# Kernel tuning notes

Measured on AMD Instinct MI355X. Metric: run time of the kernel, lower is better.

Reference implementation:

```python
"""Hybrid diffusion / flow-matching backbone: DEPTH layers over latent tokens with a context prefix.

Each layer (shared by context and latent tokens; context modulated by c_ctx, latent by c):
  h += 1/2 * gate1 * SwiGLU(adaLN(RMSNorm(h)))                       (macaron half-step FFN)
  h += gate2 * W_out [ DiffAttn | ShortGatedConv | MultiScalePool ]   (parallel head groups)
  h += 1/2 * gate3 * SwiGLU(adaLN(RMSNorm(h)))                       (macaron half-step FFN)
Inputs:  x (BATCH, SEQ, D_MODEL), c (BATCH, D_MODEL), ctx (BATCH, CTX_LEN, D_MODEL), c_ctx (D_MODEL,)
Output:  latent stream (BATCH, SEQ, D_MODEL)
"""
import math
import jax, jax.numpy as jnp
from jax import lax
import numpy as np

D_MODEL = 1024
BATCH = 16
SEQ = 2048
DEPTH = 4

GRID_W = 64
CTX_LEN = 256
ATTN_HEADS = 4
ATTN_HEAD_DIM = 64
ATTN_V_DIM = 2 * ATTN_HEAD_DIM
ATTN_WIDTH = ATTN_HEADS * ATTN_V_DIM
CONV_WIDTH = D_MODEL // 4
CONV_K = 3
POOL_WIDTH = D_MODEL // 4
POOL_WINDOWS = (2, 4, 8, 16)
POOL_GROUPS = len(POOL_WINDOWS)
POOL_GROUP_DIM = POOL_WIDTH // POOL_GROUPS
MIX_WIDTH = ATTN_WIDTH + CONV_WIDTH + POOL_WIDTH
D_FF = 2816
ROPE_BASE = 10000.0
Q_BLOCK = 128
N_MOD = 9
EPS = 1e-6
COL_SIZES = (ATTN_WIDTH, ATTN_WIDTH, ATTN_WIDTH, CONV_WIDTH, CONV_WIDTH, CONV_WIDTH, POOL_WIDTH)
COL_SPLITS = tuple(int(v) for v in np.cumsum(COL_SIZES)[:-1])
IN_COLS = sum(COL_SIZES)


def _rms(x, w):
    x32 = x.astype(jnp.float32)
    y = x32 * lax.rsqrt(jnp.mean(x32 * x32, axis=-1, keepdims=True) + EPS)
    return (y * w.astype(jnp.float32)).astype(x.dtype)


def _modulate(x, shift, scale):
    return x * (1 + scale[:, None, :]) + shift[:, None, :]


def _swiglu(x, w_gu, w_down):
    g, u = jnp.split(x @ w_gu, 2, axis=-1)
    return (jax.nn.silu(g) * u) @ w_down


def _axial_rope_tables(n_tokens):
    rows = n_tokens // GRID_W
    row = jnp.repeat(jnp.arange(rows), GRID_W).astype(jnp.float32)
    col = jnp.tile(jnp.arange(GRID_W), rows).astype(jnp.float32)
    nfreq = ATTN_HEAD_DIM // 4
    inv = ROPE_BASE ** (-jnp.arange(nfreq, dtype=jnp.float32) / nfreq)
    ang = jnp.stack([row[:, None] * inv, col[:, None] * inv], axis=1)
    return jnp.cos(ang), jnp.sin(ang)


def _apply_rope(x, cos, sin):
    xs = x.reshape(x.shape[:-1] + (2, 2, -1))
    x1, x2 = xs[..., 0, :], xs[..., 1, :]
    c = cos[None, :, None, None].astype(x.dtype)
    s = sin[None, :, None, None].astype(x.dtype)
    out = jnp.stack([x1 * c - x2 * s, x1 * s + x2 * c], axis=-2)
    return out.reshape(x.shape)


def _diff_attn(q, k, v, lam):
    s = jnp.einsum('bqhid,bkhid->bhiqk', q, k, preferred_element_type=jnp.float32)
    p = jax.nn.softmax(s * (ATTN_HEAD_DIM ** -0.5), axis=-1)
    a = p[:, :, 0] - lam * p[:, :, 1]
    return jnp.einsum('bhqk,bkhe->bqhe', a.astype(v.dtype), v)


def _diff_attn_blocked(q, k, v, lam):
    B, S = q.shape[:2]
    nb = S // Q_BLOCK
    qb = q.reshape((B, nb, Q_BLOCK) + q.shape[2:]).transpose(1, 0, 2, 3, 4, 5)
    out = lax.map(lambda qq: _diff_attn(qq, k, v, lam), qb)
    return out.transpose(1, 0, 2, 3, 4).reshape(B, S, ATTN_HEADS, ATTN_V_DIM)


def _attn_post(o, subln_w, lam_init):
    B, L = o.shape[:2]
    return (_rms(o, subln_w) * (1.0 - lam_init)).reshape(B, L, ATTN_WIDTH)


def _gated_conv(b, cg, xin, w):
    u = cg * xin
    L = u.shape[1]
    up = jnp.pad(u, ((0, 0), (1, 1), (0, 0)))
    return b * (up[:, :L] * w[0] + up[:, 1:L + 1] * w[1] + up[:, 2:] * w[2])


def _multiscale_pool(u, w_grp, scale):
    B, L, _ = u.shape
    ug = u.reshape(B, L, POOL_GROUPS, POOL_GROUP_DIM).astype(jnp.float32)
    csum = jnp.pad(jnp.cumsum(ug, axis=1), ((0, 0), (1, 0), (0, 0), (0, 0)))
    t = jnp.arange(L)
    outs = []
    for g, win in enumerate(POOL_WINDOWS):
        lo = jnp.clip(t - win // 2, 0, L)
        hi = jnp.clip(t + win // 2, 0, L)
        ssum = csum[:, hi, g] - csum[:, lo, g]
        cnt = (hi - lo).astype(jnp.float32)[None, :, None]
        outs.append(ssum / cnt - ug[:, :, g])
    pooled = jnp.stack(outs, axis=2).astype(u.dtype)
    y = jnp.einsum('blgc,gcd->blgd', pooled, w_grp).reshape(B, L, POOL_WIDTH)
    return y * scale


def _hybrid_mixer(u, uc, ctx_out, w_in, w_out, q_norm_w, k_norm_w, lam, lam_init,
                  subln_w, conv_w, pool_w, pool_scale, cos, sin):
    B, S, _ = u.shape
    Lc = uc.shape[1]
    H, dh = ATTN_HEADS, ATTN_HEAD_DIM
    if ctx_out:
        qc, kc, vc, cbc, ccc, cxc, puc = jnp.split(uc @ w_in, COL_SPLITS, axis=-1)
    else:
        kc, vc = jnp.split(uc @ w_in[:, ATTN_WIDTH:3 * ATTN_WIDTH], 2, axis=-1)
    kc = _rms(kc.reshape(B, Lc, H, 2, dh), k_norm_w)
    vc = vc.reshape(B, Lc, H, ATTN_V_DIM)
    q, k, v, cb, cc, cx, pu = jnp.split(u @ w_in, COL_SPLITS, axis=-1)
    q = _apply_rope(_rms(q.reshape(B, S, H, 2, dh), q_norm_w), cos, sin)
    k = _apply_rope(_rms(k.reshape(B, S, H, 2, dh), k_norm_w), cos, sin)
    k_all = jnp.concatenate([k, kc], axis=1)
    v_all = jnp.concatenate([v.reshape(B, S, H, ATTN_V_DIM), vc], axis=1)
    attn = _diff_attn_blocked(q, k_all, v_all, lam)
    y = jnp.concatenate([_attn_post(attn, subln_w, lam_init),
                         _gated_conv(cb, cc, cx, conv_w),
                         _multiscale_pool(pu, pool_w, pool_scale)], axis=-1) @ w_out
    if not ctx_out:
        return y, None
    qc = _rms(qc.reshape(B, Lc, H, 2, dh), q_norm_w)
    attn_c = _diff_attn(qc, kc, vc, lam)
    yc = jnp.concatenate([_attn_post(attn_c, subln_w, lam_init),
                          _gated_conv(cbc, ccc, cxc, conv_w),
                          _multiscale_pool(puc, pool_w, pool_scale)], axis=-1) @ w_out
    return y, yc


def setup_inputs(seed: int = 0) -> dict:
    key = jax.random.key(seed)
    ks = jax.random.split(key, 20)

    def n(k, shape, s):
        return jax.random.normal(k, shape, jnp.float32) * s

    return {
        "x": n(ks[0], (BATCH, SEQ, D_MODEL), 1.0),
        "c": n(ks[1], (BATCH, D_MODEL), 1.0),
        "ctx": n(ks[2], (BATCH, CTX_LEN, D_MODEL), 1.0),
        "c_ctx": n(ks[3], (D_MODEL,), 1.0),
        "norm_w": 1.0 + n(ks[4], (DEPTH, 3, D_MODEL), 0.1),
        "w_mod": n(ks[5], (DEPTH, D_MODEL, N_MOD * D_MODEL), 0.5 * D_MODEL ** -0.5),
        "b_mod": n(ks[6], (DEPTH, N_MOD * D_MODEL), 0.02),
        "ffn1_w_gu": n(ks[7], (DEPTH, D_MODEL, 2 * D_FF), D_MODEL ** -0.5),
        "ffn1_w_down": n(ks[8], (DEPTH, D_FF, D_MODEL), D_FF ** -0.5),
        "ffn2_w_gu": n(ks[9], (DEPTH, D_MODEL, 2 * D_FF), D_MODEL ** -0.5),
        "ffn2_w_down": n(ks[10], (DEPTH, D_FF, D_MODEL), D_FF ** -0.5),
        "w_in": n(ks[11], (DEPTH, D_MODEL, IN_COLS), D_MODEL ** -0.5),
        "w_out": n(ks[12], (DEPTH, MIX_WIDTH, D_MODEL), MIX_WIDTH ** -0.5),
        "q_norm_w": 1.0 + n(ks[13], (DEPTH, ATTN_HEAD_DIM), 0.1),
        "k_norm_w": 1.0 + n(ks[14], (DEPTH, ATTN_HEAD_DIM), 0.1),
        "lambda_qk": n(ks[15], (DEPTH, 4, ATTN_HEAD_DIM), 0.1),
        "subln_w": 1.0 + n(ks[16], (DEPTH, ATTN_V_DIM), 0.1),
        "conv_w": n(ks[17], (DEPTH, CONV_K, CONV_WIDTH), CONV_K ** -0.5),
        "pool_w": n(ks[18], (DEPTH, POOL_GROUPS, POOL_GROUP_DIM, POOL_GROUP_DIM), POOL_GROUP_DIM ** -0.5),
        "pool_scale": 1.0 + n(ks[19], (DEPTH, POOL_WIDTH), 0.1),
    }


def reference(x, c, ctx, c_ctx, norm_w, w_mod, b_mod, ffn1_w_gu, ffn1_w_down,
              ffn2_w_gu, ffn2_w_down, w_in, w_out, q_norm_w, k_norm_w, lambda_qk,
              subln_w, conv_w, pool_w, pool_scale):
    B, S, _ = x.shape
    cos, sin = _axial_rope_tables(S)
    silu_c = jax.nn.silu(c)
    silu_cc = jax.nn.silu(c_ctx)[None]
    h, hc = x, ctx
    for l in range(DEPTH):
        ctx_out = l < DEPTH - 1
        lam_init = 0.8 - 0.6 * math.exp(-0.3 * l)
        mod = (silu_c @ w_mod[l] + b_mod[l]).reshape(B, N_MOD, D_MODEL)
        mod_c = (silu_cc @ w_mod[l] + b_mod[l]).reshape(1, N_MOD, D_MODEL)
        m = [mod[:, i] for i in range(N_MOD)]
        mc = [mod_c[:, i] for i in range(N_MOD)]
        h = h + 0.5 * m[2][:, None] * _swiglu(_modulate(_rms(h, norm_w[l, 0]), m[0], m[1]),
                                              ffn1_w_gu[l], ffn1_w_down[l])
        hc = hc + 0.5 * mc[2][:, None] * _swiglu(_modulate(_rms(hc, norm_w[l, 0]), mc[0], mc[1]),
                                                 ffn1_w_gu[l], ffn1_w_down[l])
        lq = lambda_qk[l].astype(jnp.float32)
        lam = jnp.exp(jnp.sum(lq[0] * lq[1])) - jnp.exp(jnp.sum(lq[2] * lq[3])) + lam_init
        u = _modulate(_rms(h, norm_w[l, 1]), m[3], m[4])
        uc = _modulate(_rms(hc, norm_w[l, 1]), mc[3], mc[4])
        y, yc = _hybrid_mixer(u, uc, ctx_out, w_in[l], w_out[l], q_norm_w[l], k_norm_w[l],
                              lam, lam_init, subln_w[l], conv_w[l], pool_w[l], pool_scale[l],
                              cos, sin)
        h = h + m[5][:, None] * y
        h = h + 0.5 * m[8][:, None] * _swiglu(_modulate(_rms(h, norm_w[l, 2]), m[6], m[7]),
                                              ffn2_w_gu[l], ffn2_w_down[l])
        if ctx_out:
            hc = hc + mc[5][:, None] * yc
            hc = hc + 0.5 * mc[8][:, None] * _swiglu(_modulate(_rms(hc, norm_w[l, 2]), mc[6], mc[7]),
                                                     ffn2_w_gu[l], ffn2_w_down[l])
    return h
```

## Files before the change

### kernel.hip

```cpp
#include <hip/hip_runtime.h>
#include <hip/hip_cooperative_groups.h>
#include <cstdio>
namespace cg = cooperative_groups;

#define LAS __attribute__((address_space(3)))
typedef unsigned short bf16_t;
typedef short bf16x8 __attribute__((ext_vector_type(8)));
typedef float f32x4 __attribute__((ext_vector_type(4)));
typedef float f32x16 __attribute__((ext_vector_type(16)));
typedef unsigned u32x4 __attribute__((ext_vector_type(4)));
typedef unsigned u32x2 __attribute__((ext_vector_type(2)));

constexpr int D = 1024, NB = 16, SEQ = 2048, LCTX = 256, NLAT = NB * SEQ, NCTX = NB * LCTX, NROWS = NLAT + NCTX;
constexpr int DFF = 2816, NGU = 2 * DFF, INC = 2560, NKEYS = SEQ + LCTX, DEPTH = 4, NMODC = 9 * D;
constexpr int LDS_BYTES = 131072 + 8192;
constexpr float LOG2E = 1.4426950408889634f;

constexpr size_t OFF_WGU = 0;
constexpr size_t OFF_WDN = OFF_WGU + (size_t)8 * NGU * D * 2;
constexpr size_t OFF_WIN = OFF_WDN + (size_t)8 * D * DFF * 2;
constexpr size_t OFF_WOUT = OFF_WIN + (size_t)4 * INC * D * 2;
constexpr size_t OFF_MOD = OFF_WOUT + (size_t)4 * D * D * 2;
constexpr size_t OFF_ROPE = OFF_MOD + (size_t)4 * 17 * NMODC * 4;
constexpr size_t OFF_HC = OFF_ROPE + 8192;
constexpr size_t OFF_A = OFF_HC + (size_t)NCTX * D * 4;
constexpr size_t OFF_HID = OFF_A + (size_t)NROWS * D * 2;
constexpr size_t OFF_Q = OFF_HID;
constexpr size_t OFF_KB = OFF_Q + (size_t)NROWS * 512 * 2;
constexpr size_t OFF_VT = OFF_KB + (size_t)NROWS * 512 * 2;
constexpr size_t OFF_EW = OFF_VT + (size_t)NROWS * 512 * 2;
constexpr size_t WS_END = OFF_HID + (size_t)NROWS * DFF * 2;
static_assert(OFF_EW + (size_t)NROWS * 1024 * 2 <= WS_END, "alias region");

struct Params {
    const float *x, *c, *ctx, *c_ctx, *norm_w, *w_mod, *b_mod, *w_gu1, *w_dn1, *w_gu2, *w_dn2, *w_in, *w_out, *q_norm_w, *k_norm_w, *lambda_qk, *subln_w, *conv_w, *pool_w, *pool_scale;
    float* out; unsigned char* ws;
};

typedef const Params __attribute__((address_space(4)))* KArgP;
__device__ __forceinline__ KArgP kargs() { KArgP q = (KArgP)__builtin_amdgcn_kernarg_segment_ptr(); asm volatile("" : "+s"(q)); return q; }
__device__ __forceinline__ unsigned cvt_pk_bf16(float lo, float hi) { unsigned r; asm volatile("v_cvt_pk_bf16_f32 %0, %1, %2" : "=v"(r) : "v"(lo), "v"(hi)); return r; }
__device__ __forceinline__ int fresh_tid() { int t = threadIdx.x; asm volatile("" : "+v"(t)); return t; }
__device__ __forceinline__ float bf_lo(unsigned w) { return __uint_as_float(w << 16); }
__device__ __forceinline__ float bf_hi(unsigned w) { return __uint_as_float(w & 0xffff0000u); }
__device__ __forceinline__ float shx(float v, int mask, int lane) { return __int_as_float(__builtin_amdgcn_ds_bpermute((lane ^ mask) << 2, __float_as_int(v))); }
__device__ __forceinline__ float wave_sum(float v, int lane) {
#pragma unroll
    for (int o = 32; o >= 1; o >>= 1) v += shx(v, o, lane);
    return v;
}
__device__ __forceinline__ float wave_max(float v, int lane) {
#pragma unroll
    for (int o = 32; o >= 1; o >>= 1) v = fmaxf(v, shx(v, o, lane));
    return v;
}

constexpr int BM = 256, BK = 64, HALF = 128, HTB = HALF * BK * 2;
__device__ __forceinline__ int lds_byte(int r, int c) { const int st = (r >> 4) * 2 + (c >> 5), rr = r & 15, cc = c & 31, ob = rr * 64 + cc * 2; return st * 1024 + (ob ^ (((ob >> 9) & 1) << 5)); }
__device__ __forceinline__ void stage_rc(int b, int& R, int& C) { const int st = b / 1024, sb = b % 1024, swz = sb ^ (((sb >> 9) & 1) << 5); R = (st >> 1) * 16 + swz / 64; C = (st & 1) * 32 + (swz % 64) / 2; }

struct GUnit { int pm, pn, kind; const char* a; const char* b; };

__device__ __forceinline__ void tile_of(int L, int nM, int nN, int& pm, int& pn) {
    const int nwg = nM * nN; int wgid = L;
    { const int q = nwg / 8, r = nwg % 8, xcd = wgid % 8, off = wgid / 8; wgid = (xcd < r ? xcd * (q + 1) : r * (q + 1) + (xcd - r) * q) + off; }
    const int nig = 8 * nN, gid = wgid / nig, fm = gid * 8, gsz = (nM - fm) < 8 ? (nM - fm) : 8;
    pm = fm + ((wgid % nig) % gsz); pn = (wgid % nig) / gsz;
}

struct Sched1 {
    int nM, nN, G, c; const char* A; const char* Bt; size_t tstep;
    __device__ __forceinline__ bool next(int i, GUnit& u) const {
        const int L = i * G + c; if (L >= nM * nN) return false;
        tile_of(L, nM, nN, u.pm, u.pn); u.kind = 0; u.a = A + (size_t)u.pm * tstep; u.b = Bt + (size_t)u.pn * tstep; return true;
    }
};
struct SchedIn {
    int G, c; const char* A; const char* Win; size_t tstep;
    __device__ __forceinline__ bool next(int i, GUnit& u) const {
        const int L = i * G + c;
        if (L < 1152) { tile_of(L, 144, 8, u.pm, u.pn); u.kind = 0; u.a = A + (size_t)u.pm * tstep; u.b = Win + (size_t)u.pn * tstep; return true; }
        if (L < 1440) { tile_of(L - 1152, 2, 144, u.pm, u.pn); u.kind = 1; u.a = Win + (size_t)(8 + u.pm) * tstep; u.b = A + (size_t)u.pn * tstep; return true; }
        return false;
    }
};

struct EpiSwiGLU {
    bf16_t* hid;
    __device__ __forceinline__ void operator()(const f32x4 (&acc)[2][2][4][2], const GUnit& u, int wr, int wc, int fr, int fq) const {
        const int row0 = u.pm * BM + wr * 64 + fr;
        const int col0 = u.pn * 128 + wc * 32 + 8 * fq;
#pragma unroll
        for (int ai = 0; ai < 2; ++ai)
#pragma unroll
            for (int m = 0; m < 4; ++m) {
                float v[8];
#pragma unroll
                for (int n = 0; n < 2; ++n)
#pragma unroll
                    for (int j = 0; j < 4; ++j) {
                        const float g = acc[ai][0][m][n][j], uu = acc[ai][1][m][n][j];
                        const float sg = g * __builtin_amdgcn_rcpf(1.0f + __builtin_amdgcn_exp2f(-g * LOG2E));
                        v[n * 4 + j] = sg * uu;
                    }
                u32x4 w; w.x = cvt_pk_bf16(v[0], v[1]); w.y = cvt_pk_bf16(v[2], v[3]); w.z = cvt_pk_bf16(v[4], v[5]); w.w = cvt_pk_bf16(v[6], v[7]);
                *(u32x4*)(hid + (size_t)(row0 + ai * HALF + m * 16) * DFF + col0) = w;
            }
    }
};
struct EpiResid {
    const float* src_lat; const float* src_ctx; float* dst_lat; float* dst_ctx; const float* gate; float coef;
    __device__ __forceinline__ void operator()(const f32x4 (&acc)[2][2][4][2], const GUnit& u, int wr, int wc, int fr, int fq) const {
        const int pm = u.pm; const bool lat = pm < 128;
        const float* sp = lat ? src_lat + (size_t)pm * 256 * D : src_ctx + (size_t)(pm - 128) * 256 * D;
        float* dp = lat ? dst_lat + (size_t)pm * 256 * D : dst_ctx + (size_t)(pm - 128) * 256 * D;
        const int modrow = lat ? (pm >> 3) : 16;
        const int col0 = u.pn * BM + wc * 32 + 4 * fq;
        f32x4 gv[2][2];
#pragma unroll
        for (int bj = 0; bj < 2; ++bj)
#pragma unroll
            for (int n = 0; n < 2; ++n) gv[bj][n] = *(const f32x4*)(gate + (size_t)modrow * NMODC + col0 + bj * HALF + n * 16) * coef;
#pragma unroll
        for (int ai = 0; ai < 2; ++ai)
#pragma unroll
            for (int mp = 0; mp < 2; ++mp) {
                f32x4 rv[2][2][2];
#pragma unroll
                for (int mm = 0; mm < 2; ++mm)
#pragma unroll
                    for (int bj = 0; bj < 2; ++bj)
#pragma unroll
                        for (int n = 0; n < 2; ++n)
                            rv[mm][bj][n] = *(const f32x4*)(sp + (size_t)(wr * 64 + fr + ai * HALF + (mp * 2 + mm) * 16) * D + col0 + bj * HALF + n * 16);
#pragma unroll
                for (int mm = 0; mm < 2; ++mm)
#pragma unroll
                    for (int bj = 0; bj < 2; ++bj)
#pragma unroll
                        for (int n = 0; n < 2; ++n)
                            *(f32x4*)(dp + (size_t)(wr * 64 + fr + ai * HALF + (mp * 2 + mm) * 16) * D + col0 + bj * HALF + n * 16) = rv[mm][bj][n] + gv[bj][n] * acc[ai][bj][mp * 2 + mm][n];
            }
    }
};
struct EpiIn {
    bf16_t *Q, *KB, *VT, *EW; const float *qw, *kw; const LAS float* ropeL;
    __device__ __forceinline__ void operator()(const f32x4 (&acc)[2][2][4][2], const GUnit& u, int wr, int wc, int fr, int fq) const {
        const int pm = u.pm, pn = u.pn;
        if (u.kind == 1) {
            int b, key0; if (pn < 128) { b = pn >> 3; key0 = (pn & 7) * 256; } else { b = pn - 128; key0 = SEQ; }
#pragma unroll
            for (int ai = 0; ai < 2; ++ai)
#pragma unroll
                for (int m = 0; m < 4; ++m) {
                    const int vcol = pm * 256 + ai * HALF + wr * 64 + m * 16 + fr;
                    bf16_t* rowp = VT + (size_t)(b * 512 + vcol) * NKEYS + key0 + wc * 32 + 4 * fq;
#pragma unroll
                    for (int bj = 0; bj < 2; ++bj)
#pragma unroll
                        for (int n = 0; n < 2; ++n) {
                            const f32x4 a = acc[ai][bj][m][n]; u32x2 w; w.x = cvt_pk_bf16(a[0], a[1]); w.y = cvt_pk_bf16(a[2], a[3]);
                            *(u32x2*)(rowp + bj * HALF + n * 16) = w;
                        }
                }
            return;
        }
        const bool lat = pm < 128;
        const int rl0 = wr * 64 + fr;
        if (pn >= 4) {
#pragma unroll
            for (int ai = 0; ai < 2; ++ai)
#pragma unroll
                for (int m = 0; m < 4; ++m) {
                    bf16_t* rowp = EW + (size_t)(pm * 256 + rl0 + ai * HALF + m * 16) * 1024 + (pn - 4) * 256 + wc * 64 + 4 * fq;
#pragma unroll
                    for (int bj = 0; bj < 2; ++bj)
#pragma unroll
                        for (int n = 0; n < 2; ++n) {
                            const f32x4 a = acc[ai][bj][m][n]; u32x2 w; w.x = cvt_pk_bf16(a[0], a[1]); w.y = cvt_pk_bf16(a[2], a[3]);
                            *(u32x2*)(rowp + bj * 32 + n * 16) = w;
                        }
                }
            return;
        }
        const bool isq = pn < 2;
// ... 294 lines not shown
    f32x16 O[2][4];
#pragma unroll
    for (int i = 0; i < 2; ++i)
#pragma unroll
        for (int et = 0; et < 4; ++et)
#pragma unroll
            for (int j = 0; j < 16; ++j) O[i][et][j] = 0.f;
    float ls0 = 0.f, ls1 = 0.f;
    const char* kg = (const char*)(KB + ((size_t)(b * NKEYS + key0)) * 512 + h * 128);
    const char* vg = (const char*)(VT + ((size_t)(b * 512 + h * 128)) * NKEYS + key0);
    const int wu = __builtin_amdgcn_readfirstlane(wave);
    unsigned kgo[2], vgo[2];
#pragma unroll
    for (int i = 0; i < 2; ++i) {
        const int pc = wu + 8 * i;
        const int key = pc * 4 + (lane >> 4), c = (lane & 15) ^ (key & 15); kgo[i] = (unsigned)(key * 1024 + c * 16);
        const int e = pc * 8 + (lane >> 3), cv = (lane & 7) ^ ((e >> 1) & 7); vgo[i] = (unsigned)(e * (NKEYS * 2) + cv * 16);
    }
    const int nt = nkeys >> 6;
#define ATT_STAGE(t_, bufo_) do { _Pragma("unroll") for (int _i = 0; _i < 2; ++_i) { \
        __builtin_amdgcn_global_load_lds((const unsigned*)(kg + (size_t)(t_) * 65536 + kgo[_i]), (LAS unsigned*)(lds + (bufo_) + (wu + 8 * _i) * 1024), 16, 0, 0); \
        __builtin_amdgcn_global_load_lds((const unsigned*)(vg + (size_t)(t_) * 128 + vgo[_i]), (LAS unsigned*)(lds + (bufo_) + 16384 + (wu + 8 * _i) * 1024), 16, 0, 0); } } while (0)
    __syncthreads();
    {
        const char* qg = (const char*)(Q + (size_t)qrow0 * 512 + h * 128);
#pragma unroll
        for (int i = 0; i < 8; ++i) {
            const int pq = wu * 8 + i, row = pq * 4 + (lane >> 4), c = (lane & 15) ^ (row & 15);
            __builtin_amdgcn_global_load_lds((const unsigned*)(qg + (size_t)row * 1024 + c * 16), (LAS unsigned*)(lds + 65536 + pq * 1024), 16, 0, 0);
        }
    }
    ATT_STAGE(0, 0);
    asm volatile("s_waitcnt vmcnt(0)" ::: "memory");
    __syncthreads();
    const int rs = (r & 0x13) | ((r & 4) << 1) | ((r & 8) >> 1);
    const int qrow = wave * 32 + r, qx = qrow & 15;
    for (int t = 0; t < nt; ++t) {
        const bool more = (t + 1 < nt);
        if (more) ATT_STAGE(t + 1, ((t + 1) & 1) * 32768);
        const LAS unsigned char* Kb = lds + (t & 1) * 32768;
        const LAS unsigned char* Vb = Kb + 16384;
#pragma unroll 1
        for (int kb = 0; kb < 2; ++kb) {
            const int krow = kb * 32 + rs, kx = krow & 15;
            bf16x8 pf[2][2];
#pragma unroll
            for (int i = 0; i < 2; ++i) {
                f32x16 Sv;
#pragma unroll
                for (int j = 0; j < 16; ++j) Sv[j] = negM;
#pragma unroll
                for (int ks = 0; ks < 4; ++ks) {
                    const bf16x8 kf = *(const LAS bf16x8*)(Kb + krow * 256 + (((i * 8 + ks * 2 + h2) ^ kx) << 4));
                    const bf16x8 qf = *(const LAS bf16x8*)(lds + 65536 + qrow * 256 + (((i * 8 + ks * 2 + h2) ^ qx) << 4));
                    Sv = __builtin_amdgcn_mfma_f32_32x32x16_bf16(kf, qf, Sv, 0, 0, 0);
                }
                float psum = 0.f;
#pragma unroll
                for (int j = 0; j < 16; ++j) { Sv[j] = __builtin_amdgcn_exp2f(Sv[j]); psum += Sv[j]; }
                if (i == 0) ls0 += psum; else ls1 += psum;
#pragma unroll
                for (int s = 0; s < 2; ++s) {
                    u32x4 w; w.x = cvt_pk_bf16(Sv[8 * s + 0], Sv[8 * s + 1]); w.y = cvt_pk_bf16(Sv[8 * s + 2], Sv[8 * s + 3]);
                    w.z = cvt_pk_bf16(Sv[8 * s + 4], Sv[8 * s + 5]); w.w = cvt_pk_bf16(Sv[8 * s + 6], Sv[8 * s + 7]);
                    pf[i][s] = __builtin_bit_cast(bf16x8, w);
                }
            }
#pragma unroll
            for (int et = 0; et < 4; ++et) {
                const int e = et * 32 + r, ex = (e >> 1) & 7;
#pragma unroll
                for (int s = 0; s < 2; ++s) {
                    const bf16x8 vf = *(const LAS bf16x8*)(Vb + e * 128 + (((kb * 4 + s * 2 + h2) ^ ex) << 4));
                    O[0][et] = __builtin_amdgcn_mfma_f32_32x32x16_bf16(vf, pf[0][s], O[0][et], 0, 0, 0);
                    O[1][et] = __builtin_amdgcn_mfma_f32_32x32x16_bf16(vf, pf[1][s], O[1][et], 0, 0, 0);
                }
            }
        }
        asm volatile("s_waitcnt vmcnt(0)" ::: "memory");
        __syncthreads();
    }
    ls0 += shx(ls0, 32, lane); ls1 += shx(ls1, 32, lane);
    const float inv1 = 1.0f / ls0, inv2 = lam / ls1;
    float ss = 0.f;
#pragma unroll
    for (int et = 0; et < 4; ++et)
#pragma unroll
        for (int j = 0; j < 16; ++j) { const float o = O[0][et][j] * inv1 - O[1][et][j] * inv2; O[0][et][j] = o; ss += o * o; }
    ss += shx(ss, 32, lane);
    const float rstd = rsqrtf(ss * (1.0f / 128.0f) + 1e-6f) * post_scale;
    bf16_t* op = MIX + (size_t)(qrow0 + wave * 32 + r) * 1024 + h * 128 + 4 * h2;
#pragma unroll
    for (int et = 0; et < 4; ++et)
#pragma unroll
        for (int g4 = 0; g4 < 4; ++g4) {
            const int e0 = 32 * et + 8 * g4;
            const f32x4 w4 = *(const f32x4*)(subw + e0 + 4 * h2);
            u32x2 w; w.x = cvt_pk_bf16(O[0][et][4 * g4 + 0] * rstd * w4[0], O[0][et][4 * g4 + 1] * rstd * w4[1]);
            w.y = cvt_pk_bf16(O[0][et][4 * g4 + 2] * rstd * w4[2], O[0][et][4 * g4 + 3] * rstd * w4[3]);
            *(u32x2*)(op + e0) = w;
        }
}

__device__ __forceinline__ void ew_item(const bf16_t* EW, bf16_t* MIX, const float* convw, int row0, int row_limit) {
    for (int task = fresh_tid(); task < 192 * 64; task += 512) {
        const int row = row0 + (task >> 6), slot = task & 63;
        if (row >= row_limit) continue;
        int t, L; if (row < NLAT) { t = row & (SEQ - 1); L = SEQ; } else { t = (row - NLAT) & (LCTX - 1); L = LCTX; }
        const bf16_t* er = EW + (size_t)row * 1024;
        if (slot < 32) {
            const int c0 = slot * 8;
            float accv[8];
#pragma unroll
            for (int j = 0; j < 8; ++j) accv[j] = 0.f;
#pragma unroll
            for (int dt = -1; dt <= 1; ++dt) {
                if (t + dt < 0 || t + dt >= L) continue;
                const bf16_t* rp = er + dt * 1024;
                const u32x4 cc = *(const u32x4*)(rp + 256 + c0), cx = *(const u32x4*)(rp + 512 + c0);
                const float* wp = convw + (dt + 1) * 256 + c0;
                const f32x4 wa = *(const f32x4*)(wp), wb = *(const f32x4*)(wp + 4);
                accv[0] += bf_lo(cc.x) * bf_lo(cx.x) * wa[0]; accv[1] += bf_hi(cc.x) * bf_hi(cx.x) * wa[1];
                accv[2] += bf_lo(cc.y) * bf_lo(cx.y) * wa[2]; accv[3] += bf_hi(cc.y) * bf_hi(cx.y) * wa[3];
                accv[4] += bf_lo(cc.z) * bf_lo(cx.z) * wb[0]; accv[5] += bf_hi(cc.z) * bf_hi(cx.z) * wb[1];
                accv[6] += bf_lo(cc.w) * bf_lo(cx.w) * wb[2]; accv[7] += bf_hi(cc.w) * bf_hi(cx.w) * wb[3];
            }
            const u32x4 cb = *(const u32x4*)(er + c0);
            u32x4 w;
            w.x = cvt_pk_bf16(bf_lo(cb.x) * accv[0], bf_hi(cb.x) * accv[1]); w.y = cvt_pk_bf16(bf_lo(cb.y) * accv[2], bf_hi(cb.y) * accv[3]);
            w.z = cvt_pk_bf16(bf_lo(cb.z) * accv[4], bf_hi(cb.z) * accv[5]); w.w = cvt_pk_bf16(bf_lo(cb.w) * accv[6], bf_hi(cb.w) * accv[7]);
            *(u32x4*)(MIX + (size_t)row * 1024 + 512 + c0) = w;
        } else {
            const int ps = slot - 32, c0 = ps * 8, g = ps >> 3, half = 1 << g;
            const int lo = (t - half > 0) ? t - half : 0, hi = (t + half < L) ? t + half : L;
            float sm[8];
#pragma unroll
            for (int j = 0; j < 8; ++j) sm[j] = 0.f;
            const bf16_t* bp = er + 768 + c0 - (size_t)t * 1024;
            for (int jj = lo; jj < hi; ++jj) {
                const u32x4 v = *(const u32x4*)(bp + (size_t)jj * 1024);
                sm[0] += bf_lo(v.x); sm[1] += bf_hi(v.x); sm[2] += bf_lo(v.y); sm[3] += bf_hi(v.y);
                sm[4] += bf_lo(v.z); sm[5] += bf_hi(v.z); sm[6] += bf_lo(v.w); sm[7] += bf_hi(v.w);
            }
            const float ic = 1.0f / (float)(hi - lo);
            const u32x4 sv = *(const u32x4*)(er + 768 + c0);
            u32x4 w;
            w.x = cvt_pk_bf16(sm[0] * ic - bf_lo(sv.x), sm[1] * ic - bf_hi(sv.x)); w.y = cvt_pk_bf16(sm[2] * ic - bf_lo(sv.y), sm[3] * ic - bf_hi(sv.y));
            w.z = cvt_pk_bf16(sm[4] * ic - bf_lo(sv.z), sm[5] * ic - bf_hi(sv.z)); w.w = cvt_pk_bf16(sm[6] * ic - bf_lo(sv.w), sm[7] * ic - bf_hi(sv.w));
            *(u32x4*)(MIX + (size_t)row * 1024 + 768 + c0) = w;
        }
    }
}

__global__ void __launch_bounds__(512, 2) hymba_mega(Params p_unused) {
    extern __shared__ __attribute__((aligned(16))) unsigned char lds_raw[];
    LAS unsigned char* lds = (LAS unsigned char*)lds_raw;
    cg::grid_group grid = cg::this_grid();
    const int G = gridDim.x, bid = blockIdx.x;
#define WSP(T, off) ((T*)(q->ws + (off)))

    for (int item = bid; item < 288 + 20480 + 1; item += G) {
        if (item < 288) mod_item(lds, item);
        else if (item < 288 + 20480) conv_tile(lds, item - 288);
        else rope_item();
    }
    grid.sync();

#pragma unroll 1
    for (int l = 0; l < DEPTH; ++l) {
        const bool lastl = (l == DEPTH - 1);
        { const KArgP q = kargs();
          prep_phase((l == 0) ? q->x : q->out, (l == 0) ? q->ctx : WSP(float, OFF_HC), WSP(bf16_t, OFF_A), q->norm_w + (l * 3 + 0) * D, WSP(float, OFF_MOD) + (size_t)l * 17 * NMODC, 0, 1, NROWS); }
        grid.sync();
        { const KArgP q = kargs();
          Sched1 S{144, 22, G, bid, (const char*)WSP(bf16_t, OFF_A), (const char*)(WSP(bf16_t, OFF_WGU) + (size_t)(l * 2 + 0) * NGU * D), (size_t)256 * D * 2}; EpiSwiGLU E{WSP(bf16_t, OFF_HID)};
          gemm_phase(lds, D, S, E); }
        grid.sync();
        { const KArgP q = kargs();
          Sched1 S{144, 4, G, bid, (const char*)WSP(bf16_t, OFF_HID), (const char*)(WSP(bf16_t, OFF_WDN) + (size_t)(l * 2 + 0) * D * DFF), (size_t)256 * DFF * 2};
          EpiResid E{(l == 0) ? q->x : q->out, (l == 0) ? q->ctx : WSP(float, OFF_HC), q->out, WSP(float, OFF_HC), WSP(float, OFF_MOD) + (size_t)l * 17 * NMODC + 2 * D, 0.5f};
          gemm_phase(lds, DFF, S, E); }
        grid.sync();
        { const KArgP q = kargs();
          prep_phase(q->out, WSP(float, OFF_HC), WSP(bf16_t, OFF_A), q->norm_w + (l * 3 + 1) * D, WSP(float, OFF_MOD) + (size_t)l * 17 * NMODC, 3, 4, NROWS); }
        grid.sync();
        { const KArgP q = kargs();
          SchedIn S{G, bid, (const char*)WSP(bf16_t, OFF_A), (const char*)(WSP(bf16_t, OFF_WIN) + (size_t)l * INC * D), (size_t)256 * D * 2};
          { const int t = fresh_tid(); *(LAS f32x4*)(lds + 131072 + t * 16) = *(const f32x4*)(WSP(float, OFF_ROPE) + t * 4); __syncthreads(); }
          EpiIn E{WSP(bf16_t, OFF_Q), WSP(bf16_t, OFF_KB), WSP(bf16_t, OFF_VT), WSP(bf16_t, OFF_EW), q->q_norm_w + l * 64, q->k_norm_w + l * 64, (const LAS float*)(lds + 131072)};
          gemm_phase(lds, D, S, E); }
        grid.sync();
        {
            const KArgP q = kargs();
            const float lam_init = 0.8f - 0.6f * __expf(-0.3f * (float)l);
            const float* lq = q->lambda_qk + l * 256; const int lane = fresh_tid() & 63;
            const float sa = wave_sum(lq[lane] * lq[64 + lane], lane), sb = wave_sum(lq[128 + lane] * lq[192 + lane], lane);
            const float lam = __expf(sa) - __expf(sb) + lam_init;
            const float mq = wave_max(fabsf(q->q_norm_w[l * 64 + lane]), lane), mk = wave_max(fabsf(q->k_norm_w[l * 64 + lane]), lane);
            const float negM = -(8.0f * LOG2E * mq * mk);
            const int n_ctx = lastl ? 0 : 64;
            const int n_items = 512 + n_ctx + 192;
            for (int item = bid; item < n_items; item += G) {
                if (item < 512 + n_ctx) {
                    int b, h, qrow0, key0, nkeys;
                    if (item < 512) { b = item >> 5; h = (item >> 3) & 3; qrow0 = b * SEQ + (item & 7) * 256; key0 = 0; nkeys = NKEYS; }
                    else { const int it = item - 512; b = it >> 2; h = it & 3; qrow0 = NLAT + b * LCTX; key0 = SEQ; nkeys = LCTX; }
                    attn_item(lds, WSP(bf16_t, OFF_Q), WSP(bf16_t, OFF_KB), WSP(bf16_t, OFF_VT), WSP(bf16_t, OFF_A), b, h, qrow0, key0, nkeys, lam, negM, q->subln_w + l * 128, 1.0f - lam_init);
                } else { const int ch = item - 512 - n_ctx; ew_item(WSP(bf16_t, OFF_EW), WSP(bf16_t, OFF_A), q->conv_w + l * 768, ch * 192, lastl ? NLAT : NROWS); }
            }
        }
        grid.sync();
        const int nMr = lastl ? 128 : 144;
        { const KArgP q = kargs();
          Sched1 S{nMr, 4, G, bid, (const char*)WSP(bf16_t, OFF_A), (const char*)(WSP(bf16_t, OFF_WOUT) + (size_t)l * D * D), (size_t)256 * D * 2};
          EpiResid E{q->out, WSP(float, OFF_HC), q->out, WSP(float, OFF_HC), WSP(float, OFF_MOD) + (size_t)l * 17 * NMODC + 5 * D, 1.0f};
          gemm_phase(lds, D, S, E); }
        grid.sync();
        { const KArgP q = kargs();
          prep_phase(q->out, WSP(float, OFF_HC), WSP(bf16_t, OFF_A), q->norm_w + (l * 3 + 2) * D, WSP(float, OFF_MOD) + (size_t)l * 17 * NMODC, 6, 7, nMr * 256); }
        grid.sync();
        { const KArgP q = kargs();
          Sched1 S{nMr, 22, G, bid, (const char*)WSP(bf16_t, OFF_A), (const char*)(WSP(bf16_t, OFF_WGU) + (size_t)(l * 2 + 1) * NGU * D), (size_t)256 * D * 2}; EpiSwiGLU E{WSP(bf16_t, OFF_HID)};
          gemm_phase(lds, D, S, E); }
        grid.sync();
        { const KArgP q = kargs();
          Sched1 S{nMr, 4, G, bid, (const char*)WSP(bf16_t, OFF_HID), (const char*)(WSP(bf16_t, OFF_WDN) + (size_t)(l * 2 + 1) * D * DFF), (size_t)256 * DFF * 2};
          EpiResid E{q->out, WSP(float, OFF_HC), q->out, WSP(float, OFF_HC), WSP(float, OFF_MOD) + (size_t)l * 17 * NMODC + 8 * D, 0.5f};
          gemm_phase(lds, DFF, S, E); }
        if (!lastl) grid.sync();
    }
#undef WSP
}

extern "C" void kernel_launch(void* const* d_in, const int* in_sizes, int n_in, void* d_out, int out_size, void* d_ws, size_t ws_size, hipStream_t stream) {
    static int grid_blocks = 0;
    if (!grid_blocks) {
        int dev = 0, cus = 0, per_cu = 0;
        hipGetDevice(&dev);
        hipDeviceGetAttribute(&cus, hipDeviceAttributeMultiprocessorCount, dev);
        hipFuncSetAttribute((const void*)hymba_mega, hipFuncAttributeMaxDynamicSharedMemorySize, LDS_BYTES);
        hipOccupancyMaxActiveBlocksPerMultiprocessor(&per_cu, (const void*)hymba_mega, 512, LDS_BYTES);
        if (per_cu < 1) per_cu = 1;
        if (per_cu > 1) per_cu = 1;
        grid_blocks = cus * per_cu;
        if (ws_size < WS_END) fprintf(stderr, "kernel_launch: workspace too small: %zu < %zu\n", ws_size, (size_t)WS_END);
    }
    Params p{};
    p.x = (const float*)d_in[0]; p.c = (const float*)d_in[1]; p.ctx = (const float*)d_in[2]; p.c_ctx = (const float*)d_in[3];
    p.norm_w = (const float*)d_in[4]; p.w_mod = (const float*)d_in[5]; p.b_mod = (const float*)d_in[6];
    p.w_gu1 = (const float*)d_in[7]; p.w_dn1 = (const float*)d_in[8]; p.w_gu2 = (const float*)d_in[9]; p.w_dn2 = (const float*)d_in[10];
    p.w_in = (const float*)d_in[11]; p.w_out = (const float*)d_in[12]; p.q_norm_w = (const float*)d_in[13]; p.k_norm_w = (const float*)d_in[14];
    p.lambda_qk = (const float*)d_in[15]; p.subln_w = (const float*)d_in[16]; p.conv_w = (const float*)d_in[17]; p.pool_w = (const float*)d_in[18]; p.pool_scale = (const float*)d_in[19];
    p.out = (float*)d_out; p.ws = (unsigned char*)d_ws;
    void* args[] = {&p};
    hipError_t e = hipLaunchCooperativeKernel((const void*)hymba_mega, dim3(grid_blocks), dim3(512), args, LDS_BYTES, stream);
    if (e != hipSuccess) fprintf(stderr, "cooperative launch failed: %s (grid %d)\n", hipGetErrorString(e), grid_blocks);
}
```

Baseline: 9.680 ms.

## Replace cooperative grid.sync with hierarchical per-XCD atomic barrier

```diff
diff --git a/kernel.hip b/kernel.hip
--- a/kernel.hip
+++ b/kernel.hip
@@ -13,8 +13,21 @@
 
 constexpr int D = 1024, NB = 16, SEQ = 2048, LCTX = 256, NLAT = NB * SEQ, NCTX = NB * LCTX, NROWS = NLAT + NCTX;
 constexpr int DFF = 2816, NGU = 2 * DFF, INC = 2560, NKEYS = SEQ + LCTX, DEPTH = 4, NMODC = 9 * D;
-constexpr int LDS_BYTES = 131072 + 8192;
+constexpr int LDS_BYTES = 131072 + 8192 + 16;
 constexpr float LOG2E = 1.4426950408889634f;
+#ifndef REP_SYNC
+#define REP_SYNC 1
+#endif
+#ifndef REP_PREP
+#define REP_PREP 1
+#endif
+#ifndef REP_MIX
+#define REP_MIX 1
+#endif
+#ifndef REP_P0
+#define REP_P0 1
+#endif
+#define GRID_SYNC() do { for (int _r = 0; _r < REP_SYNC; ++_r) xcd_barrier(xbar); } while (0)
 
 constexpr size_t OFF_WGU = 0;
 constexpr size_t OFF_WDN = OFF_WGU + (size_t)8 * NGU * D * 2;
@@ -29,8 +42,9 @@
 constexpr size_t OFF_KB = OFF_Q + (size_t)NROWS * 512 * 2;
 constexpr size_t OFF_VT = OFF_KB + (size_t)NROWS * 512 * 2;
 constexpr size_t OFF_EW = OFF_VT + (size_t)NROWS * 512 * 2;
-constexpr size_t WS_END = OFF_HID + (size_t)NROWS * DFF * 2;
-static_assert(OFF_EW + (size_t)NROWS * 1024 * 2 <= WS_END, "alias region");
+constexpr size_t OFF_BAR = OFF_HID + (size_t)NROWS * DFF * 2;
+constexpr size_t WS_END = OFF_BAR + 16384;
+static_assert(OFF_EW + (size_t)NROWS * 1024 * 2 <= OFF_BAR, "alias region");
 
 struct Params {
     const float *x, *c, *ctx, *c_ctx, *norm_w, *w_mod, *b_mod, *w_gu1, *w_dn1, *w_gu2, *w_dn2, *w_in, *w_out, *q_norm_w, *k_norm_w, *lambda_qk, *subln_w, *conv_w, *pool_w, *pool_scale;
@@ -631,13 +645,80 @@
     }
 }
 
+
+#define XB_TMO      128
+#define XB_XCNT(j)  (256  + 64 * (j))
+#define XB_XSUB(j)  (1280 + 64 * (j))
+#define XB_XGEN(j)  (2304 + 64 * (j))
+#define XB_TOP      3328
+#define XB_TOPGEN   3392
+#define XCD_BAR_WORDS 3456
+#define XB_SPIN_CAP (1u << 22)
+__device__ __forceinline__ unsigned xb_ld(unsigned* p)              { return __hip_atomic_load(p, __ATOMIC_RELAXED, __HIP_MEMORY_SCOPE_AGENT); }
+__device__ __forceinline__ unsigned xb_add(unsigned* p, unsigned v) { return __hip_atomic_fetch_add(p, v, __ATOMIC_RELAXED, __HIP_MEMORY_SCOPE_AGENT); }
+__device__ __forceinline__ unsigned xb_xcc_id() { return (unsigned)__builtin_amdgcn_s_getreg((3 << 11) | 20) & 0xFu; }
+#define XB_SPIN(cond, bar) do { unsigned _sp = 0; while (cond) { __builtin_amdgcn_s_sleep(1); \
+    if ((++_sp & 255u) == 0u) { if (xb_ld(&(bar)[XB_TMO])) break; if (_sp > XB_SPIN_CAP) { atomicAdd(&(bar)[XB_TMO], 1u); break; } } } } while (0)
+struct XcdBarrier { unsigned* bar; unsigned x; volatile LAS unsigned* st; };
+__device__ __forceinline__ XcdBarrier xcd_barrier_post(unsigned* bar, volatile LAS unsigned* st) {
+    XcdBarrier b; b.bar = bar; b.x = xb_xcc_id(); b.st = st;
+    if (threadIdx.x == 0) (void)xb_add(&bar[XB_XCNT(b.x)], 1u);
+    return b;
+}
+__device__ __forceinline__ void xcd_barrier_complete(unsigned* bar, unsigned x, unsigned& nloc, unsigned& nx) {
+    const unsigned G = gridDim.x * gridDim.y * gridDim.z;
+    unsigned sum, cnt, mine, sp = 0u;
+    for (;;) {
+        sum = 0u; cnt = 0u; mine = 0u;
+#pragma unroll
+        for (unsigned j = 0; j < 16; ++j) { const unsigned c = xb_ld(&bar[XB_XCNT(j)]); sum += c; cnt += (c > 0u) ? 1u : 0u; mine = (j == x) ? c : mine; }
+        if (sum == G) break;
+        __builtin_amdgcn_s_sleep(1);
+        if ((++sp & 255u) == 0u) { if (xb_ld(&bar[XB_TMO])) break; if (sp > XB_SPIN_CAP) { atomicAdd(&bar[XB_TMO], 1u); break; } }
+    }
+    nloc = mine > 0u ? mine : 1u; nx = cnt > 0u ? cnt : 1u;
+}
+__device__ __forceinline__ void xcd_barrier(const XcdBarrier& b) {
+    asm volatile("s_waitcnt vmcnt(0)" ::: "memory");
+    __syncthreads();
+    if (threadIdx.x == 0) {
+        unsigned* bar = b.bar;
+        __builtin_amdgcn_s_waitcnt(0);
+        unsigned nloc = b.st[0], nx = b.st[1];
+        if (nloc == 0u) { xcd_barrier_complete(bar, b.x, nloc, nx); b.st[0] = nloc; b.st[1] = nx; }
+        const unsigned old = xb_add(&bar[XB_XSUB(b.x)], 1u);
+        const unsigned gen = old / nloc;
+        if (old + 1u == (gen + 1u) * nloc) {
+            __builtin_amdgcn_fence(__ATOMIC_RELEASE, "agent");
+            asm volatile("s_waitcnt vmcnt(0)" ::: "memory");
+            const unsigned og = xb_add(&bar[XB_TOP], 1u);
+            const unsigned tg = og / nx;
+            if (og + 1u == (tg + 1u) * nx) xb_add(&bar[XB_TOPGEN], 1u);
+            else XB_SPIN(xb_ld(&bar[XB_TOPGEN]) == tg, bar);
+            __builtin_amdgcn_fence(__ATOMIC_ACQUIRE, "agent");
+            xb_add(&bar[XB_XGEN(b.x)], 1u);
+            asm volatile("s_waitcnt vmcnt(0)" ::: "memory");
+        } else {
+            XB_SPIN(xb_ld(&bar[XB_XGEN(b.x)]) == gen, bar);
+            __builtin_amdgcn_fence(__ATOMIC_ACQUIRE, "agent");
+            asm volatile("s_waitcnt vmcnt(0)" ::: "memory");
+        }
+    }
+    __syncthreads();
+}
+
 __global__ void __launch_bounds__(512, 2) hymba_mega(Params p_unused) {
     extern __shared__ __attribute__((aligned(16))) unsigned char lds_raw[];
     LAS unsigned char* lds = (LAS unsigned char*)lds_raw;
     cg::grid_group grid = cg::this_grid();
     const int G = gridDim.x, bid = blockIdx.x;
 #define WSP(T, off) ((T*)(q->ws + (off)))
-
+    volatile LAS unsigned* xst = (volatile LAS unsigned*)(lds + 131072 + 8192);
+    if (threadIdx.x < 4) xst[threadIdx.x] = 0u;
+    __syncthreads();
+    const XcdBarrier xbar = xcd_barrier_post((unsigned*)(kargs()->ws + OFF_BAR), xst);
+
+    for (int rep = 0; rep < REP_P0; ++rep)
     for (int item = bid; item < 288 + 20480 + 1; item += G) {
         if (item < 288) mod_item(lds, item);
         else if (item < 288 + 20480) conv_tile(lds, item - 288);
@@ -649,26 +730,26 @@
     for (int l = 0; l < DEPTH; ++l) {
         const bool lastl = (l == DEPTH - 1);
         { const KArgP q = kargs();
-          prep_phase((l == 0) ? q->x : q->out, (l == 0) ? q->ctx : WSP(float, OFF_HC), WSP(bf16_t, OFF_A), q->norm_w + (l * 3 + 0) * D, WSP(float, OFF_MOD) + (size_t)l * 17 * NMODC, 0, 1, NROWS); }
-        grid.sync();
+          for (int rep = 0; rep < REP_PREP; ++rep) prep_phase((l == 0) ? q->x : q->out, (l == 0) ? q->ctx : WSP(float, OFF_HC), WSP(bf16_t, OFF_A), q->norm_w + (l * 3 + 0) * D, WSP(float, OFF_MOD) + (size_t)l * 17 * NMODC, 0, 1, NROWS); }
+        GRID_SYNC();
         { const KArgP q = kargs();
           Sched1 S{144, 22, G, bid, (const char*)WSP(bf16_t, OFF_A), (const char*)(WSP(bf16_t, OFF_WGU) + (size_t)(l * 2 + 0) * NGU * D), (size_t)256 * D * 2}; EpiSwiGLU E{WSP(bf16_t, OFF_HID)};
           gemm_phase(lds, D, S, E); }
-        grid.sync();
+        GRID_SYNC();
         { const KArgP q = kargs();
           Sched1 S{144, 4, G, bid, (const char*)WSP(bf16_t, OFF_HID), (const char*)(WSP(bf16_t, OFF_WDN) + (size_t)(l * 2 + 0) * D * DFF), (size_t)256 * DFF * 2};
           EpiResid E{(l == 0) ? q->x : q->out, (l == 0) ? q->ctx : WSP(float, OFF_HC), q->out, WSP(float, OFF_HC), WSP(float, OFF_MOD) + (size_t)l * 17 * NMODC + 2 * D, 0.5f};
           gemm_phase(lds, DFF, S, E); }
-        grid.sync();
+        GRID_SYNC();
         { const KArgP q = kargs();
-          prep_phase(q->out, WSP(float, OFF_HC), WSP(bf16_t, OFF_A), q->norm_w + (l * 3 + 1) * D, WSP(float, OFF_MOD) + (size_t)l * 17 * NMODC, 3, 4, NROWS); }
-        grid.sync();
+          for (int rep = 0; rep < REP_PREP; ++rep) prep_phase(q->out, WSP(float, OFF_HC), WSP(bf16_t, OFF_A), q->norm_w + (l * 3 + 1) * D, WSP(float, OFF_MOD) + (size_t)l * 17 * NMODC, 3, 4, NROWS); }
+        GRID_SYNC();
         { const KArgP q = kargs();
           SchedIn S{G, bid, (const char*)WSP(bf16_t, OFF_A), (const char*)(WSP(bf16_t, OFF_WIN) + (size_t)l * INC * D), (size_t)256 * D * 2};
           { const int t = fresh_tid(); *(LAS f32x4*)(lds + 131072 + t * 16) = *(const f32x4*)(WSP(float, OFF_ROPE) + t * 4); __syncthreads(); }
           EpiIn E{WSP(bf16_t, OFF_Q), WSP(bf16_t, OFF_KB), WSP(bf16_t, OFF_VT), WSP(bf16_t, OFF_EW), q->q_norm_w + l * 64, q->k_norm_w + l * 64, (const LAS float*)(lds + 131072)};
           gemm_phase(lds, D, S, E); }
-        grid.sync();
+        GRID_SYNC();
         {
             const KArgP q = kargs();
             const float lam_init = 0.8f - 0.6f * __expf(-0.3f * (float)l);
@@ -679,6 +760,7 @@
             const float negM = -(8.0f * LOG2E * mq * mk);
             const int n_ctx = lastl ? 0 : 64;
             const int n_items = 512 + n_ctx + 192;
+            for (int rep = 0; rep < REP_MIX; ++rep)
             for (int item = bid; item < n_items; item += G) {
                 if (item < 512 + n_ctx) {
                     int b, h, qrow0, key0, nkeys;
@@ -688,25 +770,25 @@
                 } else { const int ch = item - 512 - n_ctx; ew_item(WSP(bf16_t, OFF_EW), WSP(bf16_t, OFF_A), q->conv_w + l * 768, ch * 192, lastl ? NLAT : NROWS); }
             }
         }
-        grid.sync();
+        GRID_SYNC();
         const int nMr = lastl ? 128 : 144;
         { const KArgP q = kargs();
           Sched1 S{nMr, 4, G, bid, (const char*)WSP(bf16_t, OFF_A), (const char*)(WSP(bf16_t, OFF_WOUT) + (size_t)l * D * D), (size_t)256 * D * 2};
           EpiResid E{q->out, WSP(float, OFF_HC), q->out, WSP(float, OFF_HC), WSP(float, OFF_MOD) + (size_t)l * 17 * NMODC + 5 * D, 1.0f};
           gemm_phase(lds, D, S, E); }
-        grid.sync();
+        GRID_SYNC();
         { const KArgP q = kargs();
-          prep_phase(q->out, WSP(float, OFF_HC), WSP(bf16_t, OFF_A), q->norm_w + (l * 3 + 2) * D, WSP(float, OFF_MOD) + (size_t)l * 17 * NMODC, 6, 7, nMr * 256); }
-        grid.sync();
+          for (int rep = 0; rep < REP_PREP; ++rep) prep_phase(q->out, WSP(float, OFF_HC), WSP(bf16_t, OFF_A), q->norm_w + (l * 3 + 2) * D, WSP(float, OFF_MOD) + (size_t)l * 17 * NMODC, 6, 7, nMr * 256); }
+        GRID_SYNC();
         { const KArgP q = kargs();
           Sched1 S{nMr, 22, G, bid, (const char*)WSP(bf16_t, OFF_A), (const char*)(WSP(bf16_t, OFF_WGU) + (size_t)(l * 2 + 1) * NGU * D), (size_t)256 * D * 2}; EpiSwiGLU E{WSP(bf16_t, OFF_HID)};
           gemm_phase(lds, D, S, E); }
-        grid.sync();
+        GRID_SYNC();
         { const KArgP q = kargs();
           Sched1 S{nMr, 4, G, bid, (const char*)WSP(bf16_t, OFF_HID), (const char*)(WSP(bf16_t, OFF_WDN) + (size_t)(l * 2 + 1) * D * DFF), (size_t)256 * DFF * 2};
           EpiResid E{q->out, WSP(float, OFF_HC), q->out, WSP(float, OFF_HC), WSP(float, OFF_MOD) + (size_t)l * 17 * NMODC + 8 * D, 0.5f};
           gemm_phase(lds, DFF, S, E); }
-        if (!lastl) grid.sync();
+        if (!lastl) GRID_SYNC();
     }
 #undef WSP
 }
@@ -731,6 +813,7 @@
     p.w_in = (const float*)d_in[11]; p.w_out = (const float*)d_in[12]; p.q_norm_w = (const float*)d_in[13]; p.k_norm_w = (const float*)d_in[14];
     p.lambda_qk = (const float*)d_in[15]; p.subln_w = (const float*)d_in[16]; p.conv_w = (const float*)d_in[17]; p.pool_w = (const float*)d_in[18]; p.pool_scale = (const float*)d_in[19];
     p.out = (float*)d_out; p.ws = (unsigned char*)d_ws;
+    (void)hipMemsetAsync((unsigned char*)d_ws + OFF_BAR, 0, 16384, stream);
     void* args[] = {&p};
     hipError_t e = hipLaunchCooperativeKernel((const void*)hymba_mega, dim3(grid_blocks), dim3(512), args, LDS_BYTES, stream);
     if (e != hipSuccess) fprintf(stderr, "cooperative launch failed: %s (grid %d)\n", hipGetErrorString(e), grid_blocks);
```

Measured after the change: 9.019 ms. 1.07x faster.
